# Kernel tuning notes

Measured on AMD Instinct MI355X. Metric: run time of the kernel, lower is better.

The kernel has to match this reference:

```python
"""Hybrid decoder block (Griffin-style parallel gated branches).

One layer: pre-RMSNorm -> single combined input projection whose columns are
partitioned into (A) DSA-style sparse attention (token indexer + top-k gathered
keys, QK-norm, shared T5 relative-position bias), (B) chunked causal gMLP
spatial gating unit, and two per-channel sigmoid branch gates. Each branch is
projected to D_MODEL, merged by its gate, then one output projection and a
residual add; followed by pre-RMSNorm SwiGLU FFN with a residual add.

Input  x: (BATCH, SEQ, D_MODEL) float32
Output  : (BATCH, SEQ, D_MODEL)
"""
import math
import jax, jax.numpy as jnp
from jax import lax
import numpy as np

D_MODEL = 2048
BATCH = 4
SEQ = 2048
DEPTH = 1

N_HEADS_A = 8
HEAD_DIM_A = 128
WIDTH_A = N_HEADS_A * HEAD_DIM_A
N_IDX_HEADS = 16
IDX_DIM = 64
TOPK_MAX = 256
Q_BLOCK = 128
N_GROUPS_B = 8
GROUP_DIM_B = 128
WIDTH_B = N_GROUPS_B * GROUP_DIM_B
CHUNK = 128
D_FF = ((8 * D_MODEL + 3 * 256 - 1) // (3 * 256)) * 256
N_BUCKETS = 32
MAX_DISTANCE = 128
EPS = 1e-6
IN_SPLITS = (WIDTH_A, WIDTH_A, WIDTH_A, N_IDX_HEADS * IDX_DIM, IDX_DIM, N_IDX_HEADS,
             WIDTH_B, WIDTH_B, D_MODEL, D_MODEL)
D_IN = sum(IN_SPLITS)


def _rmsnorm(x, g):
    xf = x.astype(jnp.float32)
    y = xf * lax.rsqrt(jnp.mean(xf * xf, axis=-1, keepdims=True) + EPS)
    return (y * g.astype(jnp.float32)).astype(x.dtype)


def _t5_bucket(dist):
    max_exact = N_BUCKETS // 2
    d = jnp.maximum(dist.astype(jnp.float32), 1.0)
    large = max_exact + (jnp.log(d / max_exact) / math.log(MAX_DISTANCE / max_exact)
                         * (N_BUCKETS - max_exact)).astype(jnp.int32)
    large = jnp.minimum(large, N_BUCKETS - 1)
    return jnp.where(dist < max_exact, dist, large)


def _split_cols(proj):
    offs = np.cumsum(IN_SPLITS)[:-1].tolist()
    return jnp.split(proj, offs, axis=-1)


def _sparse_attention(q, k, v, q_idx, k_idx, w_idx, rel_bias):
    B, S = q.shape[0], q.shape[1]
    n_sel = min(TOPK_MAX, S // 4)
    n_blocks = S // Q_BLOCK
    scale = HEAD_DIM_A ** -0.5
    idx_scale = (IDX_DIM ** -0.5) * (N_IDX_HEADS ** -0.5)
    key_pos = jnp.arange(S, dtype=jnp.int32)
    b_ix = jnp.arange(B)[:, None, None]
    k_idx_f = k_idx.astype(jnp.float32)

    def block(i):
        t0 = i * Q_BLOCK
        qb = lax.dynamic_slice_in_dim(q, t0, Q_BLOCK, axis=1)
        qib = lax.dynamic_slice_in_dim(q_idx, t0, Q_BLOCK, axis=1).astype(jnp.float32)
        wib = lax.dynamic_slice_in_dim(w_idx, t0, Q_BLOCK, axis=1).astype(jnp.float32)
        q_pos = t0 + jnp.arange(Q_BLOCK, dtype=jnp.int32)
        head_scores = jax.nn.relu(jnp.einsum('bqhd,bsd->bqhs', qib, k_idx_f))
        score = jnp.einsum('bqhs,bqh->bqs', head_scores, wib) * idx_scale
        causal = key_pos[None, :] <= q_pos[:, None]
        score = jnp.where(causal[None], score, -jnp.inf)
        _, sel = lax.top_k(score, n_sel)
        k_sel = k[b_ix, sel]
        v_sel = v[b_ix, sel]
        dist = q_pos[None, :, None] - sel
        valid = dist >= 0
        bias = rel_bias[_t5_bucket(jnp.maximum(dist, 0))]
        logits = (jnp.einsum('bqhd,bqkhd->bhqk', qb, k_sel).astype(jnp.float32) * scale
                  + bias.astype(jnp.float32).transpose(0, 3, 1, 2))
        logits = jnp.where(valid[:, None], logits, -jnp.inf)
        p = jax.nn.softmax(logits, axis=-1).astype(v.dtype)
        return jnp.einsum('bhqk,bqkhd->bqhd', p, v_sel)

    out = lax.map(block, jnp.arange(n_blocks, dtype=jnp.int32))
    return out.transpose(1, 0, 2, 3, 4).reshape(B, S, WIDTH_A)


def _chunked_sgu(u, v, w_spatial, b_spatial, norm_g):
    B, S = u.shape[0], u.shape[1]
    v = _rmsnorm(v, norm_g)
    vc = v.reshape(B, S // CHUNK, CHUNK, N_GROUPS_B, GROUP_DIM_B)
    mask = jnp.tril(jnp.ones((CHUNK, CHUNK), dtype=bool))
    w = jnp.where(mask[None], w_spatial, 0.0)
    z = jnp.einsum('gts,bcsgd->bctgd', w, vc) + b_spatial.T[:, :, None]
    return u * z.reshape(B, S, WIDTH_B)


def setup_inputs(seed: int = 0) -> dict:
    key = jax.random.key(seed)
    ks = jax.random.split(key, 17)

    def nrm(k, shape, scale):
        return jax.random.normal(k, shape, jnp.float32) * scale

    return {
        "x": nrm(ks[0], (BATCH, SEQ, D_MODEL), 1.0),
        "norm1_g": 1.0 + nrm(ks[1], (DEPTH, D_MODEL), 0.02),
        "w_in": nrm(ks[2], (DEPTH, D_MODEL, D_IN), D_MODEL ** -0.5),
        "q_norm_g": 1.0 + nrm(ks[3], (DEPTH, HEAD_DIM_A), 0.02),
        "k_norm_g": 1.0 + nrm(ks[4], (DEPTH, HEAD_DIM_A), 0.02),
        "idx_k_norm_g": 1.0 + nrm(ks[5], (DEPTH, IDX_DIM), 0.02),
        "sgu_norm_g": 1.0 + nrm(ks[6], (DEPTH, WIDTH_B), 0.02),
        "w_spatial": nrm(ks[7], (DEPTH, N_GROUPS_B, CHUNK, CHUNK), 0.5 * CHUNK ** -0.5),
        "b_spatial": 1.0 + nrm(ks[8], (DEPTH, N_GROUPS_B, CHUNK), 0.1),
        "w_proj_a": nrm(ks[9], (DEPTH, WIDTH_A, D_MODEL), WIDTH_A ** -0.5),
        "w_proj_b": nrm(ks[10], (DEPTH, WIDTH_B, D_MODEL), WIDTH_B ** -0.5),
        "w_out": nrm(ks[11], (DEPTH, D_MODEL, D_MODEL), D_MODEL ** -0.5),
        "norm2_g": 1.0 + nrm(ks[12], (DEPTH, D_MODEL), 0.02),
        "w_ffn_gate": nrm(ks[13], (DEPTH, D_MODEL, D_FF), D_MODEL ** -0.5),
        "w_ffn_up": nrm(ks[14], (DEPTH, D_MODEL, D_FF), D_MODEL ** -0.5),
        "w_ffn_down": nrm(ks[15], (DEPTH, D_FF, D_MODEL), D_FF ** -0.5),
        "rel_bias": nrm(ks[16], (N_BUCKETS, N_HEADS_A), 0.5),
    }


def reference(x, norm1_g, w_in, q_norm_g, k_norm_g, idx_k_norm_g, sgu_norm_g,
              w_spatial, b_spatial, w_proj_a, w_proj_b, w_out, norm2_g,
              w_ffn_gate, w_ffn_up, w_ffn_down, rel_bias):
    B, S = x.shape[0], x.shape[1]
    for l in range(DEPTH):
        h = _rmsnorm(x, norm1_g[l])
        proj = h @ w_in[l]
        q, k, v, q_i, k_i, w_i, u_b, v_b, g_a, g_b = _split_cols(proj)
        q = _rmsnorm(q.reshape(B, S, N_HEADS_A, HEAD_DIM_A), q_norm_g[l])
        k = _rmsnorm(k.reshape(B, S, N_HEADS_A, HEAD_DIM_A), k_norm_g[l])
        v = v.reshape(B, S, N_HEADS_A, HEAD_DIM_A)
        q_i = q_i.reshape(B, S, N_IDX_HEADS, IDX_DIM)
        k_i = _rmsnorm(k_i, idx_k_norm_g[l])
        out_a = _sparse_attention(q, k, v, q_i, k_i, w_i, rel_bias)
        out_b = _chunked_sgu(jax.nn.gelu(u_b), jax.nn.gelu(v_b),
                             w_spatial[l], b_spatial[l], sgu_norm_g[l])
        merged = (jax.nn.sigmoid(g_a) * (out_a @ w_proj_a[l])
                  + jax.nn.sigmoid(g_b) * (out_b @ w_proj_b[l]))
        x = x + merged @ w_out[l]
        h = _rmsnorm(x, norm2_g[l])
        x = x + (jax.nn.silu(h @ w_ffn_gate[l]) * (h @ w_ffn_up[l])) @ w_ffn_down[l]
    return x
```

## Files before the change

### kernel.hip

```cpp
#include <hip/hip_runtime.h>
#include <hip/hip_cooperative_groups.h>
#include <cstdio>
#include <cstdint>
namespace cg = cooperative_groups;

#ifndef ONE_LAUNCH
#define ONE_LAUNCH 1
#endif
#ifndef REP_MASK
#define REP_MASK 0
#endif
#define NREP(k) (((REP_MASK >> (k)) & 1) ? 2 : 1)

#define LAS __attribute__((address_space(3)))
typedef unsigned short bf16;
typedef short bf16x8 __attribute__((ext_vector_type(8)));
typedef float f32x4 __attribute__((ext_vector_type(4)));
typedef float f32x16 __attribute__((ext_vector_type(16)));
typedef unsigned u32x4 __attribute__((ext_vector_type(4)));
typedef unsigned u32x2 __attribute__((ext_vector_type(2)));
typedef int i32x4 __attribute__((ext_vector_type(4)));
typedef int i32x8 __attribute__((ext_vector_type(8)));

constexpr int NB = 4, SEQ = 2048, DM = 2048, MTOK = NB * SEQ;
// ... 488 lines not shown
        const int rowi = 4 * (wave + 8 * j) + sub;
        const bf16* base = (j == 0) ? H1r + (size_t)rowi * 2048 : Wr + (size_t)(rowi - 32) * 2048;
        __builtin_amdgcn_global_load_lds((const unsigned*)(base + kc * 128 + ((pos ^ (rowi & 15)) * 8)), (LAS unsigned*)(buf + (wave + 8 * j) * 1024), 16, 0, 0);
    }
}
__device__ __forceinline__ void kiwi_unit(int rb, const bf16* H1, const bf16* WIN, const float* gki, bf16* KI, float* WI, LAS unsigned char* lds, int wave, int lane) {
    const int r = lane & 31, hs = lane >> 5;
    const bf16* H1r = H1 + (size_t)(rb * 32) * 2048; const bf16* Wr = WIN + (size_t)10240 * 2048;
    f32x16 acc[3];
#pragma unroll
    for (int cb = 0; cb < 3; ++cb)
#pragma unroll
        for (int i = 0; i < 16; ++i) acc[cb][i] = 0.f;
    kiwi_issue(H1r, Wr, 0, lds, wave, lane); kiwi_issue(H1r, Wr, 1, lds + 32768, wave, lane); kiwi_issue(H1r, Wr, 2, lds + 65536, wave, lane);
    asm volatile("s_waitcnt vmcnt(8)" ::: "memory"); LDS_BARRIER();
    const unsigned fbase = (unsigned)(r * 256 + (((2 * wave + hs) ^ (r & 15)) << 4));
#pragma unroll 1
    for (int kc = 0; kc < 16; ++kc) {
        LAS unsigned char* cur = lds + (kc & 3) * 32768;
        if (kc + 3 < 16) kiwi_issue(H1r, Wr, kc + 3, lds + ((kc + 3) & 3) * 32768, wave, lane);
        const bf16x8 a = *(const LAS bf16x8*)(cur + fbase);
#pragma unroll
        for (int cb = 0; cb < 3; ++cb) { const bf16x8 bfr = *(const LAS bf16x8*)(cur + (32 + 32 * cb) * 256 + fbase); acc[cb] = __builtin_amdgcn_mfma_f32_32x32x16_bf16(a, bfr, acc[cb], 0, 0, 0); }
        if (kc + 3 < 16) asm volatile("s_waitcnt vmcnt(8)" ::: "memory"); else if (kc + 2 < 16) asm volatile("s_waitcnt vmcnt(4)" ::: "memory"); else asm volatile("s_waitcnt vmcnt(0)" ::: "memory");
        LDS_BARRIER();
    }
    LAS float* part = (LAS float*)lds;
#pragma unroll
    for (int cb = 0; cb < 3; ++cb)
#pragma unroll
        for (int i = 0; i < 16; ++i) part[(wave * 48 + cb * 16 + i) * 64 + lane] = acc[cb][i];
    LDS_BARRIER();
#pragma unroll
    for (int ii = 0; ii < 2; ++ii) {
        const int i = 2 * wave + ii; float v[3];
#pragma unroll
        for (int cb = 0; cb < 3; ++cb) { float s = 0.f;
#pragma unroll
            for (int w = 0; w < 8; ++w) s += part[(w * 48 + cb * 16 + i) * 64 + lane];
            v[cb] = s; }
        float ss = v[0] * v[0] + v[1] * v[1];
        ss += __shfl_xor(ss, 1); ss += __shfl_xor(ss, 2); ss += __shfl_xor(ss, 4); ss += __shfl_xor(ss, 8); ss += __shfl_xor(ss, 16);
        const float rs = 1.0f / sqrtf(ss * (1.0f / 64.0f) + EPS);
        const size_t row = (size_t)(rb * 32 + rowoff16(i) + 4 * hs);
        KI[row * 64 + r] = (bf16)f2bf(v[0] * rs * gki[r]); KI[row * 64 + 32 + r] = (bf16)f2bf(v[1] * rs * gki[32 + r]);
        if (r < 16) WI[row * 16 + r] = v[2];
    }
    LDS_BARRIER();
}

constexpr int W8_FLAG = 0x10000;
__device__ __forceinline__ int rowmap(int mode, int n) {
    if (mode == 1) {
        if (n < 2048) return FP8_QK ? (W8_FLAG | (6144 + n)) : n;
        if (n < 3072) return W8_FLAG | (4096 + (n - 2048));
        if (n < 4096) return (FP8_QK ? 0 : 2048) + (n - 3072);
        if (n < 4160) return 10240 + (n - 4096); if (n < 4176) return 10240 + 64 + (n - 4160);
        if (n < 5200) return (FP8_QK ? 1024 : 3072) + (n - 4176);
        if (n < 6224) return W8_FLAG | (5120 + (n - 5200));
        const int j = n - 6224, gb = j >> 11, c = j & 2047; return W8_FLAG | ((c >> 7) * 256 + gb * 128 + (c & 127)); }
    if (mode == 4) return W8_FLAG | n;
    if (mode == 2) return (n >> 7) * 256 + (n & 127);
    if (mode == 3) return (n >> 7) * 256 + 128 + (n & 127);
    return n;
}
constexpr int P0_PITCH = 68, P0_WAVE_BYTES = 64 * P0_PITCH * 4;
__device__ __forceinline__ void p0_transpose_item(const float* W, int N, bf16* WT, int ldk, int koff, int mode, const float* kscale, LAS float* scr, int item, int lane, unsigned char* W8 = nullptr, int pitch8 = 2048) {
    const int nblk = (N + 63) / 64, kb = item / nblk, nb = item % nblk, k0 = 64 * kb, n0 = 64 * nb;
    const int kr = lane >> 4, nc = lane & 15; const bool ok = (n0 + 4 * nc) < N;
    const float* wp = W + (size_t)(k0 + kr) * N + n0 + 4 * nc;
    f32x4 v[16];
#pragma unroll
    for (int i = 0; i < 16; ++i) v[i] = ok ? __builtin_nontemporal_load((const f32x4*)(wp + (size_t)(4 * i) * N)) : (f32x4){0.f, 0.f, 0.f, 0.f};
#pragma unroll
    for (int i = 0; i < 16; ++i) *(LAS f32x4*)(scr + (4 * i + kr) * P0_PITCH + 4 * nc) = v[i];
    LDS_WAIT(); asm volatile("" ::: "memory");
    const int c = lane & 7, ng = lane >> 3;
    f32x4 ks0 = (f32x4){1.f, 1.f, 1.f, 1.f}, ks1 = ks0;
    if (kscale) { ks0 = *(const f32x4*)(kscale + k0 + 8 * c); ks1 = *(const f32x4*)(kscale + k0 + 8 * c + 4); }
#pragma unroll
    for (int j = 0; j < 2; ++j) {
        const int nn = 4 * (ng + 8 * j);
        f32x4 r[8];
#pragma unroll
        for (int kk = 0; kk < 8; ++kk) r[kk] = *(const LAS f32x4*)(scr + (8 * c + kk) * P0_PITCH + nn) * (kk < 4 ? ks0[kk] : ks1[kk - 4]);
        const int rm = (n0 + nn < N) ? rowmap(mode, n0 + nn) : 0;
        if (((mode == 1 || mode == 4) && (rm & W8_FLAG)) || (mode == 5 && k0 < FFN_KF)) {
            {
                unsigned char* op8 = W8 + (size_t)(rm & (W8_FLAG - 1)) * pitch8 + k0 + 8 * c;
#pragma unroll
                for (int e = 0; e < 4; ++e) { u32x2 o; o.x = pk4_fp8(r[0][e] * GATE_WSCALE, r[1][e] * GATE_WSCALE, r[2][e] * GATE_WSCALE, r[3][e] * GATE_WSCALE); o.y = pk4_fp8(r[4][e] * GATE_WSCALE, r[5][e] * GATE_WSCALE, r[6][e] * GATE_WSCALE, r[7][e] * GATE_WSCALE); __builtin_nontemporal_store(o, (u32x2*)(op8 + (size_t)e * pitch8)); }
            }
        } else if (n0 + nn < N) {
            bf16* op = WT + (size_t)rm * ldk + koff + k0 + 8 * c;
#pragma unroll
            for (int e = 0; e < 4; ++e) { u32x4 o; o.x = pk2(r[0][e], r[1][e]); o.y = pk2(r[2][e], r[3][e]); o.z = pk2(r[4][e], r[5][e]); o.w = pk2(r[6][e], r[7][e]); __builtin_nontemporal_store(o, (u32x4*)(op + (size_t)e * ldk)); }
        }
    }
    LDS_WAIT(); asm volatile("" ::: "memory");
}
__device__ __forceinline__ void p0_prologue(const Ptrs& P, LAS unsigned char* lds, int vcu, int G) {
    const int tid = threadIdx.x, lane = tid & 63, wave = __builtin_amdgcn_readfirstlane(tid >> 6);
    unsigned char* ws = P.ws;
    LAS float* scr = (LAS float*)(lds + wave * P0_WAVE_BYTES);
    const int gw = vcu * 8 + wave, NGW = G * 8;
    bf16* WIN = (bf16*)(ws + WS_WIN); bf16* WAB = (bf16*)(ws + WS_WAB); bf16* WOUT = (bf16*)(ws + WS_WOUT); bf16* W1 = (bf16*)(ws + WS_W1); bf16* W2 = (bf16*)(ws + WS_W2);
    unsigned char* H1F8 = (unsigned char*)P.out + OUT_H1F8; unsigned char* W8 = (unsigned char*)P.out + OUT_W8;
    constexpr int I_IN = 32 * 162, I_A = 16 * 32, I_O = 32 * 32, I_G = 32 * 88, I_D = 88 * 32;
    constexpr int NITEMS = I_IN + 2 * I_A + I_O + 2 * I_G + I_D;
    for (int it = gw; it < NITEMS; it += NGW) {
        int r = it;
        if (r < I_IN) { p0_transpose_item(P.w_in, DIN, WIN, 2048, 0, 1, nullptr, scr, r, lane, W8); continue; } r -= I_IN;
        if (r < I_A) { p0_transpose_item(P.w_proj_a, 2048, WAB, 2048, 0, 4, nullptr, scr, r, lane, (unsigned char*)WAB, 4096); continue; } r -= I_A;
        if (r < I_A) { p0_transpose_item(P.w_proj_b, 2048, WAB, 2048, 1024, 0, nullptr, scr, r, lane); continue; } r -= I_A;
        if (r < I_O) { p0_transpose_item(P.w_out, 2048, WOUT, 2048, 0, 0, nullptr, scr, r, lane); continue; } r -= I_O;
        if (r < I_G) { p0_transpose_item(P.w_gate, DFF, W1, 2048, 0, 2, P.norm2_g, scr, r, lane); continue; } r -= I_G;
        if (r < I_G) { p0_transpose_item(P.w_up, DFF, W1, 2048, 0, 3, P.norm2_g, scr, r, lane); continue; } r -= I_G;
        p0_transpose_item(P.w_down, 2048, W2, DFF, 0, 5, nullptr, scr, r, lane, (unsigned char*)W2, DFF * 2);
    }
    for (int rr = DIN + gw; rr < NIN; rr += NGW) { u32x4* p = (u32x4*)(WIN + (size_t)rr * 2048); for (int j = lane; j < 256; j += 64) p[j] = (u32x4){0u, 0u, 0u, 0u}; }
    bf16* H1 = (bf16*)(ws + WS_H1);
    for (int m = gw; m < MTOK; m += NGW) {
        const f32x4* xr = (const f32x4*)(P.x + (size_t)m * DM) + lane; const f32x4* gr = (const f32x4*)P.norm1_g + lane;
        f32x4 v[8]; float s = 0.f;
#pragma unroll
        for (int j = 0; j < 8; ++j) { v[j] = __builtin_nontemporal_load(xr + 64 * j); s += (v[j][0] * v[j][0] + v[j][1] * v[j][1]) + (v[j][2] * v[j][2] + v[j][3] * v[j][3]); }
        const float rs = 1.0f / sqrtf(wave_sum(s) * (1.0f / DM) + EPS);
        u32x2* o = (u32x2*)(H1 + (size_t)m * DM) + lane; unsigned* o8 = (unsigned*)(H1F8 + (size_t)m * DM) + lane;
#pragma unroll
        for (int j = 0; j < 8; ++j) { const f32x4 gg = gr[64 * j]; const float h0 = v[j][0] * rs * gg[0], h1 = v[j][1] * rs * gg[1], h2 = v[j][2] * rs * gg[2], h3 = v[j][3] * rs * gg[3];
            u32x2 w; w.x = pk2(h0, h1); w.y = pk2(h2, h3); __builtin_nontemporal_store(w, o + 64 * j); __builtin_nontemporal_store(pk4_fp8(h0, h1, h2, h3), o8 + 64 * j); }
    }
    const int gt = vcu * 512 + tid, NGT = G * 512;
    bf16* WSP = (bf16*)(ws + WS_WSP); float* TBL = (float*)(ws + WS_TBL);
    for (int i = gt; i < NG * CHUNK * CHUNK; i += NGT) { const int s = i & 127, t = (i >> 7) & 127; WSP[i] = (bf16)f2bf(s <= t ? P.w_spatial[i] : 0.f); }
    for (int i = gt; i < NH * 132; i += NGT) { const int h = i / 132, d = i % 132; const int bk = d < 128 ? (int)T5_BUCKET[d] : 31; TBL[i] = P.rel_bias[bk * NH + h] * LOG2E; }
}

constexpr int IDX_ROW = 2048, IDX_WAVE_BYTES = 2 * IDX_ROW * 4;
__device__ __forceinline__ float half_min(float v) { v = fminf(v, __shfl_xor(v, 1)); v = fminf(v, __shfl_xor(v, 2)); v = fminf(v, __shfl_xor(v, 4)); v = fminf(v, __shfl_xor(v, 8)); return fminf(v, __shfl_xor(v, 16)); }
__device__ __forceinline__ float half_max(float v) { v = fmaxf(v, __shfl_xor(v, 1)); v = fmaxf(v, __shfl_xor(v, 2)); v = fmaxf(v, __shfl_xor(v, 4)); v = fmaxf(v, __shfl_xor(v, 8)); return fmaxf(v, __shfl_xor(v, 16)); }
__device__ __forceinline__ void indexer_unit(int b, int tb, const bf16* QI, const bf16* KI, const float* WI, unsigned* MASK, LAS unsigned char* lds, int wave, int lane, int mode = 0) {
    const int r = lane & 31, hs = lane >> 5;
    const int qa = tb * 16 + 2 * wave;
    const int cmax = (qa + 1) >> 5;
    const int aq = qa + ((r >> 2) & 1), ah = (r & 3) + 4 * (r >> 3);
    const bf16* ap = QI + ((size_t)(b * SEQ + aq)) * 1024 + ah * 64 + 8 * hs;
    bf16x8 af[4];
#pragma unroll
    for (int kk = 0; kk < 4; ++kk) af[kk] = *(const bf16x8*)(ap + 16 * kk);
    const int myq = qa + hs;
    const f32x4* wp = (const f32x4*)(WI + (size_t)(b * SEQ + myq) * 16);
    float wg[16];
#pragma unroll
    for (int j = 0; j < 4; ++j) { const f32x4 t = wp[j]; wg[4 * j] = t[0]; wg[4 * j + 1] = t[1]; wg[4 * j + 2] = t[2]; wg[4 * j + 3] = t[3]; }
    const bf16* kib = KI + (size_t)(b * SEQ) * 64;
    const unsigned kio = (unsigned)((8 * wave + (lane >> 3)) * 64 + (((lane & 7) ^ (((8 * wave + (lane >> 3)) >> 1) & 7)) * 8)) * 2u;
#define IDX_ISSUE(ch, buf) do { _Pragma("unroll") for (int _j = 0; _j < 4; ++_j) \
        __builtin_amdgcn_global_load_lds((const unsigned*)((const char*)kib + (size_t)(ch) * 32768 + (size_t)_j * 8192 + kio), (LAS unsigned*)((buf) + (wave + 8 * _j) * 1024), 16, 0, 0); } while (0)
    const unsigned fb = (unsigned)(r * 128 + ((((r >> 1) & 7) ^ hs) << 4));
    float u[64];
    float mn4[4] = {INFINITY, INFINITY, INFINITY, INFINITY}, mx4[4] = {-INFINITY, -INFINITY, -INFINITY, -INFINITY};
    if (mode != 2) {
        IDX_ISSUE(0, lds);
        if (8 <= cmax) { IDX_ISSUE(1, lds + 32768); asm volatile("s_waitcnt vmcnt(4)" ::: "memory"); } else asm volatile("s_waitcnt vmcnt(0)" ::: "memory");
        LDS_BARRIER();
    }
#pragma unroll
    for (int ch = 0; ch < 8; ++ch) {
        if (8 * ch <= cmax && mode != 2) {
            LAS unsigned char* cur = lds + (ch % 3) * 32768;
            const bool ahead = (ch + 2 < 8) && (8 * (ch + 2) <= cmax);
            if (ahead) IDX_ISSUE(ch + 2, lds + ((ch + 2) % 3) * 32768);
#pragma unroll
            for (int j = 0; j < 8; ++j) {
                const int c = 8 * ch + j;
                {
                    f32x16 acc;
#pragma unroll
                    for (int i = 0; i < 16; ++i) acc[i] = 0.f;
#pragma unroll
                    for (int kk = 0; kk < 4; ++kk) { const bf16x8 kf = *(const LAS bf16x8*)(cur + j * 4096 + (fb ^ (unsigned)(kk << 5))); acc = __builtin_amdgcn_mfma_f32_32x32x16_bf16(af[kk], kf, acc, 0, 0, 0); }
                    float s4[4] = {0.f, 0.f, 0.f, 0.f};
#pragma unroll
                    for (int i = 0; i < 16; ++i) { const float av = acc[i]; const int rb = __float_as_int(av); s4[i & 3] += wg[i] * __int_as_float(rb > 0 ? rb : 0); }
                    const float sv = (s4[0] + s4[1]) + (s4[2] + s4[3]); const bool ok = (32 * c + r <= myq);
                    u[c] = ok ? sv : -INFINITY; mx4[j & 3] = fmaxf(mx4[j & 3], ok ? sv : -INFINITY); mn4[j & 3] = fminf(mn4[j & 3], ok ? sv : INFINITY);
                }
            }
            if (ahead) asm volatile("s_waitcnt vmcnt(4)" ::: "memory"); else asm volatile("s_waitcnt vmcnt(0)" ::: "memory");
            LDS_BARRIER();
        } else {
#pragma unroll
            for (int j = 0; j < 8; ++j) u[8 * ch + j] = -INFINITY;
        }
    }
#undef IDX_ISSUE
    if (mode == 1) return;
    float T = -3.0e38f;
    if (qa >= 256) {
        float L = half_min(fminf(fminf(mn4[0], mn4[1]), fminf(mn4[2], mn4[3]))), H = half_max(fmaxf(fmaxf(mx4[0], mx4[1]), fmaxf(mx4[2], mx4[3])));
        bool done0 = false, done1 = false;
        for (int it = 0; it < 48; ++it) {
            const float mid = 0.5f * L + 0.5f * H;
            int cn4[4] = {0, 0, 0, 0};
#pragma unroll
            for (int g = 0; g < 8; ++g)
                if (8 * g <= cmax) {
#pragma unroll
                    for (int j = 0; j < 8; ++j) cn4[j & 3] += (u[8 * g + j] >= mid) ? 1 : 0;
                }
            int cnt = (cn4[0] + cn4[1]) + (cn4[2] + cn4[3]);
            cnt += __builtin_amdgcn_update_dpp(0, cnt, 0xB1, 0xF, 0xF, true);
            cnt += __builtin_amdgcn_update_dpp(0, cnt, 0x4E, 0xF, 0xF, true);
            cnt += __builtin_amdgcn_update_dpp(0, cnt, 0x141, 0xF, 0xF, true);
            cnt += __builtin_amdgcn_update_dpp(0, cnt, 0x140, 0xF, 0xF, true);
            const int c0 = __builtin_amdgcn_readlane(cnt, 0) + __builtin_amdgcn_readlane(cnt, 16);
            const int c1 = __builtin_amdgcn_readlane(cnt, 32) + __builtin_amdgcn_readlane(cnt, 48);
            const int mine = hs ? c1 : c0; const bool mydone = hs ? done1 : done0;
            if (!mydone) { if (mine == 256) T = mid; else if (mine > 256) L = mid; else H = mid; }
            done0 |= (c0 == 256); done1 |= (c1 == 256);
            if (done0 && done1) break;
        }
        if (!(hs ? done1 : done0)) T = L;
    }
    unsigned wl4[4] = {0u, 0u, 0u, 0u}, wh4[4] = {0u, 0u, 0u, 0u};
#pragma unroll
    for (int g = 0; g < 8; ++g)
        if (8 * g <= cmax) {
#pragma unroll
            for (int j = 0; j < 8; ++j) {
                const int c = 8 * g + j;
                const unsigned long long bal = __ballot(u[c] >= T);
                const unsigned blo = (unsigned)bal, bhi = (unsigned)(bal >> 32);
                asm volatile("s_nop 3\n\tv_writelane_b32 %0, %2, %4\n\tv_writelane_b32 %1, %3, %4" : "+v"(wl4[j & 3]), "+v"(wh4[j & 3]) : "s"(blo), "s"(bhi), "i"(c));
            }
            __builtin_amdgcn_sched_barrier(0);
        }
    const unsigned wlo = (wl4[0] | wl4[1]) | (wl4[2] | wl4[3]), whi = (wh4[0] | wh4[1]) | (wh4[2] | wh4[3]);
    MASK[(size_t)(b * SEQ + qa) * 64 + lane] = wlo; MASK[(size_t)(b * SEQ + qa + 1) * 64 + lane] = whi;
    LDS_WAIT();
}

__device__ __forceinline__ void sgu_unit(int b, int c, int g, const bf16* WSP, const bf16* VBT, const bf16* U, const float* rowsq_vb, float vbscale, const float* sgu_g, const float* bsp, bf16* OAB, LAS float* rsl, int wave, int lane) {
    const int tb = (wave >> 1) * 32, dblk = (wave & 1) * 64, r = lane & 31, hs = lane >> 5;
    LAS float* rw = rsl + wave * 128;
    const float q0 = rowsq_vb[b * SEQ + c * CHUNK + lane], q1 = rowsq_vb[b * SEQ + c * CHUNK + 64 + lane];
    f32x16 acc[2];
#pragma unroll
    for (int i = 0; i < 16; ++i) { acc[0][i] = 0.f; acc[1][i] = 0.f; }
    const int kkmax = 2 * (wave >> 1) + 1;
    u32x4 raw[8]; bf16x8 vfr[8][2];
#pragma unroll
    for (int kk = 0; kk < 8; ++kk)
        if (kk <= kkmax) {
            raw[kk] = *(const u32x4*)(WSP + (size_t)(g * CHUNK + tb + r) * CHUNK + 16 * kk + 8 * hs);
#pragma unroll
            for (int j2 = 0; j2 < 2; ++j2) vfr[kk][j2] = *(const bf16x8*)(VBT + ((size_t)(b * 1024 + g * 128 + dblk + 32 * j2 + r)) * 2048 + c * CHUNK + 16 * kk + 8 * hs);
        }
    const int t = tb + r; const size_t row = (size_t)(b * SEQ + c * CHUNK + t); const float bt = bsp[g * CHUNK + t];
    u32x2 uraw[2][4];
#pragma unroll
    for (int j2 = 0; j2 < 2; ++j2)
#pragma unroll
        for (int q4 = 0; q4 < 4; ++q4) uraw[j2][q4] = *(const u32x2*)(U + row * 1024 + g * 128 + dblk + 32 * j2 + 8 * q4 + 4 * hs);
    rw[lane] = 1.0f / sqrtf(q0 * vbscale + EPS); rw[64 + lane] = 1.0f / sqrtf(q1 * vbscale + EPS);
    LDS_WAIT();
#pragma unroll
    for (int kk = 0; kk < 8; ++kk)
        if (kk <= kkmax) {
            const LAS float* rp = rw + 16 * kk + 8 * hs;
            u32x4 sc;
            sc.x = pk2(bf2f(raw[kk].x & 0xffffu) * rp[0], bf2f(raw[kk].x >> 16) * rp[1]); sc.y = pk2(bf2f(raw[kk].y & 0xffffu) * rp[2], bf2f(raw[kk].y >> 16) * rp[3]);
            sc.z = pk2(bf2f(raw[kk].z & 0xffffu) * rp[4], bf2f(raw[kk].z >> 16) * rp[5]); sc.w = pk2(bf2f(raw[kk].w & 0xffffu) * rp[6], bf2f(raw[kk].w >> 16) * rp[7]);
            const bf16x8 wfr = __builtin_bit_cast(bf16x8, sc);
#pragma unroll
            for (int j2 = 0; j2 < 2; ++j2) acc[j2] = __builtin_amdgcn_mfma_f32_32x32x16_bf16(vfr[kk][j2], wfr, acc[j2], 0, 0, 0);
        }
#pragma unroll
    for (int j2 = 0; j2 < 2; ++j2)
#pragma unroll
        for (int q4 = 0; q4 < 4; ++q4) {
            const int d = g * 128 + dblk + 32 * j2 + 8 * q4 + 4 * hs;
            const f32x4 gd = *(const f32x4*)(sgu_g + d); const u32x2 uw = uraw[j2][q4]; f32x4 uv, o;
            uv[0] = bf2f(uw.x & 0xffffu); uv[1] = bf2f(uw.x >> 16); uv[2] = bf2f(uw.y & 0xffffu); uv[3] = bf2f(uw.y >> 16);
#pragma unroll
            for (int e = 0; e < 4; ++e) o[e] = uv[e] * (acc[j2][4 * q4 + e] * gd[e] + bt);
            store_bf16x4(OAB + row * 2048 + 1024 + d, o);
        }
    LDS_WAIT();
}

constexpr int AT_TILE = 16384, AT_BUF = 65536;
__device__ __forceinline__ void attn_issue(const bf16* Kg, const bf16* Vg, int s, LAS unsigned char* buf, int wave, unsigned voffK, unsigned voffV) {
#pragma unroll
    for (int tt = 0; tt < 2; ++tt)
#pragma unroll
        for (int j = 0; j < 2; ++j) {
            const int blk = wave + 8 * j;
            __builtin_amdgcn_global_load_lds((const unsigned*)((const char*)Kg + (size_t)(2 * s + tt) * 131072 + (size_t)j * 65536 + voffK), (LAS unsigned*)(buf + tt * AT_TILE + blk * 1024), 16, 0, 0);
            __builtin_amdgcn_global_load_lds((const unsigned*)((const char*)Vg + (size_t)(2 * s + tt) * 128 + (size_t)j * 262144 + voffV), (LAS unsigned*)(buf + 2 * AT_TILE + tt * AT_TILE + blk * 1024), 16, 0, 0);
        }
}
__device__ __forceinline__ void attn_unit(int b, int h, int iq, const bf16* Q, const bf16* K, const bf16* VT, const unsigned* MASK, const LAS float* tbl, bf16* OAB, LAS unsigned char* lds, int wave, int lane) {
    const int tid = threadIdx.x, qg = wave & 3, kg = wave >> 2, r = lane & 31, hs = lane >> 5;
    const int qw = 128 * iq + 32 * qg;
    const size_t qrow = (size_t)(b * SEQ + qw + r);
    const bf16* Kg = K + (size_t)(b * SEQ) * 1024 + h * HD;
    const bf16* Vg = VT + (size_t)(b * 1024 + h * HD) * 2048;
    const int nsteps = iq + 1;
    const int rq = 4 * wave + (lane >> 4);
    const unsigned voffK = (unsigned)(rq * 1024 + (((lane & 15) ^ (rq & 15)) * 8)) * 2u;
    const unsigned voffV = (unsigned)((8 * wave + (lane >> 3)) * 2048 + (((lane & 7) ^ (rq & 7)) * 8)) * 2u;
    attn_issue(Kg, Vg, 0, lds, wave, voffK, voffV);
    {
        const char* Qg = (const char*)(Q + (size_t)(b * SEQ + 128 * iq) * 1024 + h * HD);
#pragma unroll
        for (int j = 0; j < 4; ++j) __builtin_amdgcn_global_load_lds((const unsigned*)(Qg + (size_t)j * 65536 + voffK), (LAS unsigned*)(lds + AT_BUF + (wave + 8 * j) * 1024), 16, 0, 0);
    }
    u32x2 mw = *(const u32x2*)(MASK + qrow * 64 + 2 * kg);
    f32x16 o[4];
#pragma unroll
    for (int db = 0; db < 4; ++db)
#pragma unroll
        for (int i = 0; i < 16; ++i) o[db][i] = 0.f;
    float mref = 0.f, lrun = 0.f;
    const float c31 = tbl[128];
    const unsigned kbase = (unsigned)(r * 256 + (((r & 15) ^ hs) << 4));
    const unsigned vbase = (unsigned)(r * 128 + ((((r >> 1) & 7) ^ hs) << 4));
    AT_WAIT_BARRIER();
    bf16x8 qf[8];
#pragma unroll
    for (int kk = 0; kk < 8; ++kk) qf[kk] = *(const LAS bf16x8*)(lds + AT_BUF + qg * 8192 + (kbase ^ (unsigned)(kk << 5)));
    LDS_BARRIER();
    for (int s = 0; s < nsteps; ++s) {
        LAS unsigned char* cur = lds + (s & 1) * AT_BUF; LAS unsigned char* nxt = lds + ((s + 1) & 1) * AT_BUF;
        const bool more = (s + 1 < nsteps);
        if (more) attn_issue(Kg, Vg, s + 1, nxt, wave, voffK, voffV);
        const int t = 2 * s + kg;
        u32x2 mwn = mw;
        if (more) mwn = *(const u32x2*)(MASK + qrow * 64 + 2 * (t + 2));
        f32x16 p[2];
        const LAS unsigned char* Kt = cur + kg * AT_TILE;
        unsigned kofs = kbase; asm volatile("" : "+v"(kofs));
        const bool far = (qw - (64 * t + 63)) >= 113;
        if (far) {
            const int cb = __float_as_int(c31 - mref);
#pragma unroll
            for (int kb = 0; kb < 2; ++kb) {
                const int word = (int)((kb == 0 ? mw.x : mw.y) >> (4 * hs));
#pragma unroll
                for (int i = 0; i < 16; ++i) { const int tmask = __builtin_amdgcn_sbfe(word, rowoff16(i), 1); int rr; asm("v_bfi_b32 %0, %1, %2, %3" : "=v"(rr) : "v"(tmask), "v"(cb), "v"((int)0xFF800000)); p[kb][i] = __int_as_float(rr); }
            }
        } else {
            const int dist0 = (qw + r) - (64 * t + 4 * hs);
#pragma unroll
            for (int kb = 0; kb < 2; ++kb) {
                const int word = (int)((kb == 0 ? mw.x : mw.y) >> (4 * hs));
#pragma unroll
                for (int i = 0; i < 16; ++i) {
                    int di = dist0 - 32 * kb - rowoff16(i); di = di < 0 ? 0 : (di > 128 ? 128 : di);
                    const int cb = __float_as_int(tbl[di] - mref); const int tmask = __builtin_amdgcn_sbfe(word, rowoff16(i), 1); int rr;
                    asm("v_bfi_b32 %0, %1, %2, %3" : "=v"(rr) : "v"(tmask), "v"(cb), "v"((int)0xFF800000)); p[kb][i] = __int_as_float(rr);
                }
            }
        }
#pragma unroll
        for (int kb = 0; kb < 2; ++kb)
#pragma unroll
            for (int kk = 0; kk < 8; ++kk) {
                const bf16x8 kf = *(const LAS bf16x8*)(Kt + kb * 8192 + (kofs ^ (unsigned)(kk << 5)));
                p[kb] = __builtin_amdgcn_mfma_f32_32x32x16_bf16(kf, qf[kk], p[kb], 0, 0, 0);
            }
        float mx4[4] = {-INFINITY, -INFINITY, -INFINITY, -INFINITY};
#pragma unroll
        for (int kb = 0; kb < 2; ++kb)
#pragma unroll
            for (int i = 0; i < 16; ++i) { const float v = p[kb][i]; mx4[i & 3] = fmaxf(mx4[i & 3], v); }
        float mx = fmaxf(fmaxf(mx4[0], mx4[1]), fmaxf(mx4[2], mx4[3]));
        mx = fmaxf(mx, __shfl_xor(mx, 32));
        if (__any(mx > 8.0f)) {
            const float d = fmaxf(mx, 0.f), f = __builtin_amdgcn_exp2f(-d);
            mref += d; lrun *= f;
#pragma unroll
            for (int kb = 0; kb < 2; ++kb)
#pragma unroll
                for (int i = 0; i < 16; ++i) p[kb][i] -= d;
#pragma unroll
            for (int db = 0; db < 4; ++db)
#pragma unroll
                for (int i = 0; i < 16; ++i) o[db][i] *= f;
        }
        float ls4[4] = {0.f, 0.f, 0.f, 0.f};
#pragma unroll
        for (int kb = 0; kb < 2; ++kb)
#pragma unroll
            for (int i = 0; i < 16; ++i) { const float pv = p[kb][i]; const float e = __builtin_amdgcn_exp2f(pv); p[kb][i] = e; ls4[i & 3] += e; }
        lrun += (ls4[0] + ls4[1]) + (ls4[2] + ls4[3]);
        const LAS unsigned char* Vt = cur + 2 * AT_TILE + kg * AT_TILE;
        unsigned vofs = vbase; asm volatile("" : "+v"(vofs));
#pragma unroll
        for (int s4 = 0; s4 < 4; ++s4) {
            const int kb = s4 >> 1, e0 = 8 * (s4 & 1);
            u32x4 w; w.x = pk2(p[kb][e0], p[kb][e0 + 1]); w.y = pk2(p[kb][e0 + 2], p[kb][e0 + 3]); w.z = pk2(p[kb][e0 + 4], p[kb][e0 + 5]); w.w = pk2(p[kb][e0 + 6], p[kb][e0 + 7]);
            const bf16x8 pf = __builtin_bit_cast(bf16x8, w);
#pragma unroll
            for (int db = 0; db < 4; ++db) {
                const bf16x8 vf = *(const LAS bf16x8*)(Vt + db * 4096 + (vofs ^ (unsigned)((2 * s4) << 4)));
                o[db] = __builtin_amdgcn_mfma_f32_32x32x16_bf16(vf, pf, o[db], 0, 0, 0);
            }
        }
        mw = mwn;
        AT_WAIT_BARRIER();
    }
    lrun += __shfl_xor(lrun, 32);
    LAS float* comb = (LAS float*)(lds + qg * 16896);
    if (kg == 1) {
#pragma unroll
        for (int db = 0; db < 4; ++db)
#pragma unroll
            for (int i = 0; i < 16; ++i) comb[(db * 16 + i) * 64 + lane] = o[db][i];
        comb[4096 + lane] = mref; comb[4160 + lane] = lrun;
    }
    LDS_BARRIER();
    if (kg == 0) {
        const float m1 = comb[4096 + lane], l1 = comb[4160 + lane];
        const float mm = fmaxf(mref, m1);
        const float a0 = __builtin_amdgcn_exp2f(mref - mm), a1 = __builtin_amdgcn_exp2f(m1 - mm);
        const float inv = 1.0f / (lrun * a0 + l1 * a1);
        const float s0 = a0 * inv, s1 = a1 * inv;
        LAS unsigned char* stg = lds + 69632 + qg * 8704;
#pragma unroll
        for (int db = 0; db < 4; ++db)
#pragma unroll
            for (int i4 = 0; i4 < 4; ++i4) {
                float v[4];
#pragma unroll
                for (int e = 0; e < 4; ++e) { const int i = 4 * i4 + e; v[e] = o[db][i] * s0 + comb[(db * 16 + i) * 64 + lane] * s1; }
                *(LAS unsigned*)(stg + r * 144 + (32 * db + 8 * i4 + 4 * hs)) = pk4_fp8(v[0] * OA_SCALE, v[1] * OA_SCALE, v[2] * OA_SCALE, v[3] * OA_SCALE);
            }
        LDS_WAIT();
#pragma unroll
        for (int j = 0; j < 4; ++j) {
            const int cid = lane + 64 * j, row = cid >> 3, ch = cid & 7;
            const u32x4 v = *(const LAS u32x4*)(stg + row * 144 + ch * 16);
            *(u32x4*)((unsigned char*)OAB + ((size_t)(b * SEQ + qw + row)) * 4096 + h * HD + ch * 16) = v;
        }
    }
    LDS_BARRIER();
}

#define XB_TMO      128
#define XB_XCNT(j)  (256  + 64 * (j))
#define XB_XSUB(j)  (1280 + 64 * (j))
#define XB_XGEN(j)  (2304 + 64 * (j))
#define XB_TOP      3328
#define XB_TOPGEN   3392
#define XCD_BAR_WORDS 3456
#define XB_SPIN_CAP (1u << 22)
__device__ __forceinline__ unsigned xb_ld(unsigned* p)              { return __hip_atomic_load(p, __ATOMIC_RELAXED, __HIP_MEMORY_SCOPE_AGENT); }
__device__ __forceinline__ unsigned xb_add(unsigned* p, unsigned v) { return __hip_atomic_fetch_add(p, v, __ATOMIC_RELAXED, __HIP_MEMORY_SCOPE_AGENT); }
__device__ __forceinline__ unsigned xb_xcc_id() { return (unsigned)__builtin_amdgcn_s_getreg((3 << 11) | 20) & 0xFu; }
#define XB_SPIN(cond, bar) do { unsigned _sp = 0; while (cond) { __builtin_amdgcn_s_sleep(1); \
    if ((++_sp & 255u) == 0u) { if (xb_ld(&(bar)[XB_TMO])) break; if (_sp > XB_SPIN_CAP) { atomicAdd(&(bar)[XB_TMO], 1u); break; } } } } while (0)
struct XcdBarrier { unsigned* bar; unsigned x; volatile LAS unsigned* st; };
__device__ __forceinline__ XcdBarrier xcd_barrier_post(unsigned* bar, volatile LAS unsigned* st) {
    XcdBarrier b; b.bar = bar; b.x = xb_xcc_id(); b.st = st;
    if (threadIdx.x == 0) (void)xb_add(&bar[XB_XCNT(b.x)], 1u);
    return b;
}
__device__ __forceinline__ void xcd_barrier_complete(unsigned* bar, unsigned x, unsigned& nloc, unsigned& nx) {
    const unsigned G = gridDim.x * gridDim.y * gridDim.z;
    unsigned sum, cnt, mine, sp = 0u;
    for (;;) {
        sum = 0u; cnt = 0u; mine = 0u;
#pragma unroll
        for (unsigned j = 0; j < 16; ++j) { const unsigned c = xb_ld(&bar[XB_XCNT(j)]); sum += c; cnt += (c > 0u) ? 1u : 0u; mine = (j == x) ? c : mine; }
        if (sum == G) break;
        __builtin_amdgcn_s_sleep(1);
        if ((++sp & 255u) == 0u) { if (xb_ld(&bar[XB_TMO])) break; if (sp > XB_SPIN_CAP) { atomicAdd(&bar[XB_TMO], 1u); break; } }
    }
    nloc = mine > 0u ? mine : 1u; nx = cnt > 0u ? cnt : 1u;
}
__device__ __forceinline__ void xcd_barrier(const XcdBarrier& b) {
    asm volatile("s_waitcnt vmcnt(0)" ::: "memory");
    __syncthreads();
    if (threadIdx.x == 0) {
        unsigned* bar = b.bar;
        __builtin_amdgcn_s_waitcnt(0);
        unsigned nloc = b.st[0], nx = b.st[1];
        if (nloc == 0u) { xcd_barrier_complete(bar, b.x, nloc, nx); b.st[0] = nloc; b.st[1] = nx; }
        const unsigned old = xb_add(&bar[XB_XSUB(b.x)], 1u);
        const unsigned gen = old / nloc;
        if (old + 1u == (gen + 1u) * nloc) {
            __builtin_amdgcn_fence(__ATOMIC_RELEASE, "agent");
            asm volatile("s_waitcnt vmcnt(0)" ::: "memory");
            const unsigned og = xb_add(&bar[XB_TOP], 1u);
            const unsigned tg = og / nx;
            if (og + 1u == (tg + 1u) * nx) xb_add(&bar[XB_TOPGEN], 1u);
            else XB_SPIN(xb_ld(&bar[XB_TOPGEN]) == tg, bar);
            __builtin_amdgcn_fence(__ATOMIC_ACQUIRE, "agent");
            xb_add(&bar[XB_XGEN(b.x)], 1u);
            asm volatile("s_waitcnt vmcnt(0)" ::: "memory");
        } else {
            XB_SPIN(xb_ld(&bar[XB_XGEN(b.x)]) == gen, bar);
            __builtin_amdgcn_fence(__ATOMIC_ACQUIRE, "agent");
            asm volatile("s_waitcnt vmcnt(0)" ::: "memory");
        }
    }
    __syncthreads();
}

struct Args { Ptrs p; int ph_lo, ph_hi, vbrep, mode; };
constexpr int NPHASE = 8;

__global__ void __launch_bounds__(512, 2) fwd(Args args) {
    extern __shared__ __attribute__((aligned(16))) unsigned char lds_raw[];
    LAS unsigned char* lds = (LAS unsigned char*)lds_raw;
    const Ptrs& P = args.p; unsigned char* ws = P.ws;
    const int tid = threadIdx.x, lane = tid & 63, wave = __builtin_amdgcn_readfirstlane(tid >> 6);
    const int G = gridDim.x, bx = blockIdx.x;
    const int vcu = (G % 8 == 0) ? (bx % 8) * (G / 8) + bx / 8 : bx;
    const int lo = args.ph_lo, hi = args.ph_hi;
#ifndef PHASE_MASK
#define PHASE_MASK 0xff
#endif
#define IN(k) (((PHASE_MASK >> (k)) & 1) && lo <= (k) && (k) < hi)
#if ONE_LAUNCH
    volatile LAS unsigned* bst = (volatile LAS unsigned*)(lds + LDS_BYTES - 64);
    if (tid < 16) bst[tid] = 0u;
    {
        unsigned* ctl = (unsigned*)(ws + WS_CTL);
        for (int i = bx * 512 + tid; i < (int)(CTL_BYTES / 4); i += G * 512) __hip_atomic_store(&ctl[i], 0u, __ATOMIC_RELAXED, __HIP_MEMORY_SCOPE_AGENT);
        asm volatile("s_waitcnt vmcnt(0)" ::: "memory");
    }
    __syncthreads();
    if (tid == 0) __builtin_amdgcn_fence(__ATOMIC_RELEASE, "agent");
    cg::this_grid().sync();
    XcdBarrier xbar = xcd_barrier_post((unsigned*)(ws + WS_CTL + CTL_BAR), bst);
#define SEAM(k) do { if (IN(k) && IN((k) + 1)) { xcd_barrier(xbar); if (NREP(13) == 2) xcd_barrier(xbar); } } while (0)
#else
#define SEAM(k) do { } while (0)
#endif
    bf16* WIN = (bf16*)(ws + WS_WIN); bf16* WAB = (bf16*)(ws + WS_WAB); bf16* WOUT = (bf16*)(ws + WS_WOUT); bf16* W1 = (bf16*)(ws + WS_W1); bf16* W2 = (bf16*)(ws + WS_W2);
    bf16* H1 = (bf16*)(ws + WS_H1); bf16* OAB = (bf16*)(ws + WS_OAB); bf16* ACT = (bf16*)(ws + WS_ACT);
    bf16* Qb = (bf16*)(ws + WS_Q); bf16* Kb = (bf16*)(ws + WS_K); bf16* VT = (bf16*)(ws + WS_VT); bf16* QI = (bf16*)(ws + WS_QI);
    bf16* Ub = (bf16*)(ws + WS_U); bf16* VBT = (bf16*)(ws + WS_VBT); bf16* X1B = (bf16*)(ws + WS_X1B); const unsigned char* GA = ws + WS_GA; const unsigned char* GB = ws + WS_GB;
    bf16* KI = (bf16*)(ws + WS_KI); float* WI = (float*)(ws + WS_WI); bf16* WSP = (bf16*)(ws + WS_WSP); float* TBL = (float*)(ws + WS_TBL);
    unsigned* MASK = (unsigned*)(ws + WS_MASK); bf16* MERGED = (bf16*)(ws + WS_MERGED);
    float* rowsq_vb = (float*)(ws + WS_CTL + CTL_ROWSQ_VB); float* rowsq2 = (float*)(ws + WS_CTL + CTL_ROWSQ2);

    if (IN(0)) for (int rep = 0; rep < NREP(0); ++rep) { p0_prologue(P, lds, vcu, G); }
    SEAM(0);
    if (IN(1)) for (int rep = 0; rep < NREP(1); ++rep) {
        { pg8::Gemm g{H1, WIN, MTOK, P1_NB16, DM, DM, DM}; pg8::StaticOrder S; S.init(MTOK, P1_NB16, G, bx);
          EpiIn<false> E{ws, P.q_norm_g, P.k_norm_g};
          pg8::gemm_phase<EpiIn<false>, pg8::NoMid, NREP(12)>(lds, g, S, E); }
        { pg8::Gemm g{(const pg8::bf16_t*)((const unsigned char*)P.out + OUT_H1F8), (const pg8::bf16_t*)((const unsigned char*)P.out + OUT_W8), MTOK, P1_NF8, DM / 2, DM / 2, DM / 2}; pg8::StaticOrder S; S.init(MTOK, P1_NF8, G, bx);
          EpiIn<true> E{ws, P.q_norm_g, P.k_norm_g};
          pg8::gemm_phase<EpiIn<true>, pg8::NoMid, 1, pg8::StaticOrder, true>(lds, g, S, E); }
        for (int rb = bx; rb < MTOK / 32; rb += G) kiwi_unit(rb, H1, WIN, P.idx_k_norm_g, KI, WI, lds, wave, lane);
    }
    SEAM(1);
    if (IN(2)) for (int rep = 0; rep < NREP(2); ++rep) {
        for (int r2 = 0; r2 < NREP(8); ++r2)
        for (int p = vcu; p < 256; p += G) { const int b = p >> 6, i = p & 63; indexer_unit(b, i, QI, KI, WI, MASK, lds, wave, lane, args.mode); indexer_unit(b, 127 - i, QI, KI, WI, MASK, lds, wave, lane, args.mode); }
        __syncthreads();
        if (args.mode == 0)
        for (int r2 = 0; r2 < NREP(9); ++r2)
        for (int un = vcu; un < 512; un += G) { const int b = un >> 7, c = (un >> 3) & 15, g = un & 7; sgu_unit(b, c, g, WSP, VBT, Ub, rowsq_vb, 1.0f / (float)(WBW * NREP(1) * NREP(12) * args.vbrep), P.sgu_norm_g, P.b_spatial, OAB, (LAS float*)(lds + SCR_OFF), wave, lane); }
    }
    SEAM(2);
    if (IN(3)) for (int rep = 0; rep < NREP(3); ++rep) {
        LAS float* tbl = (LAS float*)(lds + SCR_OFF);
        for (int p = vcu; p < 256; p += G) {
            const int b = p >> 6, h = (p >> 3) & 7, i = p & 7;
            __syncthreads();
            if (tid < 132) tbl[tid] = TBL[h * 132 + tid];
            __syncthreads();
            attn_unit(b, h, i, Qb, Kb, VT, MASK, tbl, OAB, lds, wave, lane);
            attn_unit(b, h, 15 - i, Qb, Kb, VT, MASK, tbl, OAB, lds, wave, lane);
        }
    }
    SEAM(3);
    if (IN(4)) for (int rep = 0; rep < NREP(4); ++rep) {
        pg8::Gemm g{OAB, WAB, MTOK, DM, 1536, DM, DM, 8}; pg8::StaticOrder S; S.init(MTOK, DM, G, bx);
        EpiMerge E{GB, MERGED}; MidMerge H{GA, GB, 1.0f / (GATE_WSCALE * OA_SCALE)}; pg8::gemm_phase<EpiMerge, MidMerge, 1, pg8::StaticOrder, 2>(lds, g, S, E, H);
    }
    SEAM(4);
    if (IN(5)) for (int rep = 0; rep < NREP(5); ++rep) {
        pg8::Gemm g{MERGED, WOUT, MTOK, DM, DM, DM, DM}; pg8::StaticOrder S; S.init(MTOK, DM, G, bx);
        EpiOut E{P.x, X1B, rowsq2}; pg8::gemm_phase(lds, g, S, E);
    }
    SEAM(5);
    if (IN(6)) for (int rep = 0; rep < NREP(6); ++rep) {
        { pg8::Gemm g{X1B, W1, MTOK, 10240, DM, DM, DM}; pg8::StaticOrder S; S.init(MTOK, 10240, G, bx); EpiFfnUp E{rowsq2, ACT, 0}; pg8::gemm_phase(lds, g, S, E); }
        if (G == 256) {
            const int xcd = bx & 7, idx = bx >> 3, t = xcd * 16 + (idx >> 1), half = idx & 1;
            pg8::Gemm g{X1B + half * 1024, W1 + (size_t)10240 * 2048 + half * 1024, MTOK, 1024, 1024, DM, DM}; pg8::OneUnit S{t >> 2, t & 3};
            EpiFfnUpPair E{rowsq2, ACT, 40, half, (float*)(ws + WS_SLAB) + (size_t)t * 65536, (unsigned*)(ws + WS_CTL + CTL_PAIR) + t * 16};
            pg8::gemm_phase<EpiFfnUpPair, pg8::NoMid, 1, pg8::OneUnit>(lds, g, S, E);
        } else {
            pg8::Gemm g{X1B, W1 + (size_t)10240 * 2048, MTOK, 1024, DM, DM, DM}; pg8::StaticOrder S; S.init(MTOK, 1024, G, bx); EpiFfnUp E{rowsq2, ACT, 40}; pg8::gemm_phase(lds, g, S, E);
        }
    }
    SEAM(6);
    if (IN(7)) for (int rep = 0; rep < NREP(7); ++rep) {
        pg8::Gemm g{ACT, W2, MTOK, DM, FFN_T8 * 64 + (DFF - FFN_KF), DFF, DFF, FFN_T8}; pg8::StaticOrder S; S.init(MTOK, DM, G, bx);
        EpiFfnDown E{X1B, P.out}; MidScale H{1.0f / GATE_WSCALE}; pg8::gemm_phase<EpiFfnDown, MidScale, 1, pg8::StaticOrder, 2>(lds, g, S, E, H);
    }
#undef IN
#undef SEAM
}

extern "C" void kernel_launch(void* const* d_in, const int* in_sizes, int n_in, void* d_out, int out_size, void* d_ws, size_t ws_size, hipStream_t stream) {
    static int grid = 0;
    if (grid == 0) {
        if (n_in != 17 || in_sizes[0] != MTOK * DM || out_size != MTOK * DM || ws_size < WS_END) { fprintf(stderr, "kernel_launch: unexpected shapes (n_in %d, in0 %d, out %d, ws %zu < %zu); nothing launched\n", n_in, n_in > 0 ? in_sizes[0] : -1, out_size, ws_size, (size_t)WS_END); grid = -1; return; }
        int dev = 0, cus = 0;
        if (hipGetDevice(&dev) != hipSuccess || hipDeviceGetAttribute(&cus, hipDeviceAttributeMultiprocessorCount, dev) != hipSuccess) { grid = -1; return; }
        if (hipFuncSetAttribute((const void*)fwd, hipFuncAttributeMaxDynamicSharedMemorySize, LDS_BYTES) != hipSuccess) { fprintf(stderr, "kernel_launch: hipFuncSetAttribute failed\n"); grid = -1; return; }
        int per_cu = 0;
        if (hipOccupancyMaxActiveBlocksPerMultiprocessor(&per_cu, (const void*)fwd, 512, LDS_BYTES) != hipSuccess || per_cu < 1) { fprintf(stderr, "kernel_launch: occupancy query says %d blocks per CU\n", per_cu); (void)hipGetLastError(); grid = -1; return; }
        grid = cus;
    }
    if (grid < 0) return;
#if !ONE_LAUNCH
    (void)hipMemsetAsync((char*)d_ws + WS_CTL, 0, CTL_BYTES, stream);
#endif
    Args a{};
    const float** pp = (const float**)&a.p;
    for (int i = 0; i < 17; ++i) pp[i] = (const float*)d_in[i];
    a.p.out = (float*)d_out; a.p.ws = (unsigned char*)d_ws;
#if ONE_LAUNCH
    a.ph_lo = 0; a.ph_hi = NPHASE; a.vbrep = 1; a.mode = 0;
    void* kargs[] = {&a};
    hipError_t e = hipLaunchCooperativeKernel((const void*)fwd, dim3(grid), dim3(512), kargs, LDS_BYTES, stream);
    if (e != hipSuccess) fprintf(stderr, "cooperative launch failed: %s (grid %d)\n", hipGetErrorString(e), grid);
#else
#ifndef ML_REP_PHASE
#define ML_REP_PHASE -1
#endif
    a.vbrep = (ML_REP_PHASE == 1) ? 2 : 1; a.mode = 0;
#ifndef ML_P2_MODE
#define ML_P2_MODE 0
#endif
    for (int ph = 0; ph < NPHASE; ++ph) { a.ph_lo = ph; a.ph_hi = ph + 1; if (ph == 2 && ML_P2_MODE) { a.mode = ML_P2_MODE; hipLaunchKernelGGL(fwd, dim3(grid), dim3(512), LDS_BYTES, stream, a); a.mode = 0; }
        for (int k = 0; k < ((ph == ML_REP_PHASE) ? 2 : 1); ++k) hipLaunchKernelGGL(fwd, dim3(grid), dim3(512), LDS_BYTES, stream, a); }
#endif
}
```

Measured before the change: 982.3 us.

## Prefetch next attention unit's first KV tile and load Q directly to registers

```diff
diff --git a/kernel.hip b/kernel.hip
--- a/kernel.hip
+++ b/kernel.hip
@@ -814,7 +814,7 @@
             __builtin_amdgcn_global_load_lds((const unsigned*)((const char*)Vg + (size_t)(2 * s + tt) * 128 + (size_t)j * 262144 + voffV), (LAS unsigned*)(buf + 2 * AT_TILE + tt * AT_TILE + blk * 1024), 16, 0, 0);
         }
 }
-__device__ __forceinline__ void attn_unit(int b, int h, int iq, const bf16* Q, const bf16* K, const bf16* VT, const unsigned* MASK, const LAS float* tbl, bf16* OAB, LAS unsigned char* lds, int wave, int lane) {
+__device__ __forceinline__ void attn_unit(int b, int h, int iq, const bf16* Q, const bf16* K, const bf16* VT, const unsigned* MASK, const LAS float* tbl, bf16* OAB, LAS unsigned char* lds, int wave, int lane, int par, bool have_tile0, bool prefetch_next) {
     const int tid = threadIdx.x, qg = wave & 3, kg = wave >> 2, r = lane & 31, hs = lane >> 5;
     const int qw = 128 * iq + 32 * qg;
     const size_t qrow = (size_t)(b * SEQ + qw + r);
@@ -824,12 +824,10 @@
     const int rq = 4 * wave + (lane >> 4);
     const unsigned voffK = (unsigned)(rq * 1024 + (((lane & 15) ^ (rq & 15)) * 8)) * 2u;
     const unsigned voffV = (unsigned)((8 * wave + (lane >> 3)) * 2048 + (((lane & 7) ^ (rq & 7)) * 8)) * 2u;
-    attn_issue(Kg, Vg, 0, lds, wave, voffK, voffV);
-    {
-        const char* Qg = (const char*)(Q + (size_t)(b * SEQ + 128 * iq) * 1024 + h * HD);
-#pragma unroll
-        for (int j = 0; j < 4; ++j) __builtin_amdgcn_global_load_lds((const unsigned*)(Qg + (size_t)j * 65536 + voffK), (LAS unsigned*)(lds + AT_BUF + (wave + 8 * j) * 1024), 16, 0, 0);
-    }
+    if (!have_tile0) attn_issue(Kg, Vg, 0, lds + (par & 1) * AT_BUF, wave, voffK, voffV);
+    bf16x8 qf[8];
+#pragma unroll
+    for (int kk = 0; kk < 8; ++kk) qf[kk] = *(const bf16x8*)(Q + qrow * 1024 + h * HD + 16 * kk + 8 * hs);
     u32x2 mw = *(const u32x2*)(MASK + qrow * 64 + 2 * kg);
     f32x16 o[4];
 #pragma unroll
@@ -841,14 +839,11 @@
     const unsigned kbase = (unsigned)(r * 256 + (((r & 15) ^ hs) << 4));
     const unsigned vbase = (unsigned)(r * 128 + ((((r >> 1) & 7) ^ hs) << 4));
     AT_WAIT_BARRIER();
-    bf16x8 qf[8];
-#pragma unroll
-    for (int kk = 0; kk < 8; ++kk) qf[kk] = *(const LAS bf16x8*)(lds + AT_BUF + qg * 8192 + (kbase ^ (unsigned)(kk << 5)));
-    LDS_BARRIER();
     for (int s = 0; s < nsteps; ++s) {
-        LAS unsigned char* cur = lds + (s & 1) * AT_BUF; LAS unsigned char* nxt = lds + ((s + 1) & 1) * AT_BUF;
+        LAS unsigned char* cur = lds + ((s + par) & 1) * AT_BUF; LAS unsigned char* nxt = lds + ((s + 1 + par) & 1) * AT_BUF;
         const bool more = (s + 1 < nsteps);
         if (more) attn_issue(Kg, Vg, s + 1, nxt, wave, voffK, voffV);
+        else if (prefetch_next) attn_issue(Kg, Vg, 0, nxt, wave, voffK, voffV);
         const int t = 2 * s + kg;
         u32x2 mwn = mw;
         if (more) mwn = *(const u32x2*)(MASK + qrow * 64 + 2 * (t + 2));
@@ -926,29 +921,31 @@
         AT_WAIT_BARRIER();
     }
     lrun += __shfl_xor(lrun, 32);
-    LAS float* comb = (LAS float*)(lds + qg * 16896);
+    LAS unsigned char* ebase = lds + ((nsteps - 1 + par) & 1) * AT_BUF;
+    LAS unsigned* comb = (LAS unsigned*)(ebase + qg * 8704); LAS float* combf = (LAS float*)(ebase + qg * 8704 + 8192);
     if (kg == 1) {
 #pragma unroll
         for (int db = 0; db < 4; ++db)
 #pragma unroll
-            for (int i = 0; i < 16; ++i) comb[(db * 16 + i) * 64 + lane] = o[db][i];
-        comb[4096 + lane] = mref; comb[4160 + lane] = lrun;
+            for (int i2 = 0; i2 < 8; ++i2) comb[(db * 8 + i2) * 64 + lane] = pk2(o[db][2 * i2], o[db][2 * i2 + 1]);
+        combf[lane] = mref; combf[64 + lane] = lrun;
     }
     LDS_BARRIER();
     if (kg == 0) {
-        const float m1 = comb[4096 + lane], l1 = comb[4160 + lane];
+        const float m1 = combf[lane], l1 = combf[64 + lane];
         const float mm = fmaxf(mref, m1);
         const float a0 = __builtin_amdgcn_exp2f(mref - mm), a1 = __builtin_amdgcn_exp2f(m1 - mm);
         const float inv = 1.0f / (lrun * a0 + l1 * a1);
         const float s0 = a0 * inv, s1 = a1 * inv;
-        LAS unsigned char* stg = lds + 69632 + qg * 8704;
+        LAS unsigned char* stg = ebase + 34816 + qg * 4608;
 #pragma unroll
         for (int db = 0; db < 4; ++db)
 #pragma unroll
             for (int i4 = 0; i4 < 4; ++i4) {
                 float v[4];
-#pragma unroll
-                for (int e = 0; e < 4; ++e) { const int i = 4 * i4 + e; v[e] = o[db][i] * s0 + comb[(db * 16 + i) * 64 + lane] * s1; }
+                const unsigned c01 = comb[(db * 8 + 2 * i4) * 64 + lane], c23 = comb[(db * 8 + 2 * i4 + 1) * 64 + lane];
+                v[0] = o[db][4 * i4] * s0 + bf2f(c01 & 0xffffu) * s1; v[1] = o[db][4 * i4 + 1] * s0 + bf2f(c01 >> 16) * s1;
+                v[2] = o[db][4 * i4 + 2] * s0 + bf2f(c23 & 0xffffu) * s1; v[3] = o[db][4 * i4 + 3] * s0 + bf2f(c23 >> 16) * s1;
                 *(LAS unsigned*)(stg + r * 144 + (32 * db + 8 * i4 + 4 * hs)) = pk4_fp8(v[0] * OA_SCALE, v[1] * OA_SCALE, v[2] * OA_SCALE, v[3] * OA_SCALE);
             }
         LDS_WAIT();
@@ -1090,8 +1087,8 @@
             __syncthreads();
             if (tid < 132) tbl[tid] = TBL[h * 132 + tid];
             __syncthreads();
-            attn_unit(b, h, i, Qb, Kb, VT, MASK, tbl, OAB, lds, wave, lane);
-            attn_unit(b, h, 15 - i, Qb, Kb, VT, MASK, tbl, OAB, lds, wave, lane);
+            attn_unit(b, h, i, Qb, Kb, VT, MASK, tbl, OAB, lds, wave, lane, 0, false, true);
+            attn_unit(b, h, 15 - i, Qb, Kb, VT, MASK, tbl, OAB, lds, wave, lane, (i + 1) & 1, true, false);
         }
     }
     SEAM(3);
```

Measured after the change: 980.5 us. No clear change (-0.2%).
